# Kernel tuning notes

Hardware: AMD Instinct MI355X
Metric: run time of the kernel (lower is better)

The kernel has to match this reference:

```python
import math
import jax, jax.numpy as jnp
from jax import lax

D_MODEL = 1024
BATCH = 16
SEQ = 2048
DEPTH = 2

CTX_LEN = 256
GRID_W = 64
Q_BLOCK = 128
ROPE_THETA = 10000.0
EPS = 1e-6
HEAD_DIM = 64
N_BRANCH = 4
BRANCH_WIDTH = 4 * HEAD_DIM
MLA_HEADS = 4
MLA_Q_LORA = 192
MLA_KV_LORA = 128
MLA_NOPE = 64
MLA_ROPE = 32
MLA_V = 64
MLA_QK = MLA_NOPE + MLA_ROPE
NA_HEADS = 4
NA_ROWS = 8
NA_COLS = 16
DIFF_HEADS = 4
DIFF_DIM = 32
GQA_HEADS = 4
GQA_KV_HEADS = 2
D_FF = 4 * D_MODEL
SPLIT_SIZES = (MLA_Q_LORA, MLA_KV_LORA, MLA_ROPE,
               3 * NA_HEADS * HEAD_DIM,
               3 * DIFF_HEADS * 2 * DIFF_DIM,
               (GQA_HEADS + 2 * GQA_KV_HEADS) * HEAD_DIM,
               N_BRANCH * D_MODEL)
IN_COLS = sum(SPLIT_SIZES)


def rmsnorm(x, g):
    xf = x.astype(jnp.float32)
    y = xf * lax.rsqrt(jnp.mean(xf * xf, axis=-1, keepdims=True) + EPS)
    return (y * g.astype(jnp.float32)).astype(x.dtype)


def modulate(h, shift, scale):
    return h * (1.0 + scale) + shift


def split_last(z, sizes):
    parts, start = [], 0
    for n in sizes:
        parts.append(z[..., start:start + n])
        start += n
    return parts


def flat_heads(o):
    return o.reshape(*o.shape[:2], -1)


def rope_tables(rows, cols, rot_dim):
    n = rot_dim // 4
    inv_freq = jnp.power(ROPE_THETA, -jnp.arange(n, dtype=jnp.float32) / n)
    ang_r = rows.astype(jnp.float32)[:, None] * inv_freq
    ang_c = cols.astype(jnp.float32)[:, None] * inv_freq
    ang = jnp.concatenate([ang_r, ang_r, ang_c, ang_c], axis=-1)
    return jnp.cos(ang), jnp.sin(ang)


def apply_rope(t, cos, sin):
    shape = (cos.shape[0],) + (1,) * (t.ndim - 3) + (cos.shape[-1],)
    cos, sin = cos.reshape(shape), sin.reshape(shape)
    t1, t2, t3, t4 = jnp.split(t, 4, axis=-1)
    rot = jnp.concatenate([-t2, t1, -t4, t3], axis=-1)
    return (t * cos + rot * sin).astype(t.dtype)


def sweep_query_blocks(fn, q):
    B, S = q.shape[:2]
    nb = S // Q_BLOCK
    qb = jnp.moveaxis(q.reshape(B, nb, Q_BLOCK, *q.shape[2:]), 1, 0)
    out = lax.map(fn, qb)
    return jnp.moveaxis(out, 0, 1).reshape(B, S, *out.shape[3:])


def gqa_attention(q, k, v):
    B, _, H, d = q.shape
    n_kv = k.shape[2]
    G = H // n_kv
    scale = d ** -0.5

    def block(qb):
        qb = qb.reshape(B, Q_BLOCK, n_kv, G, d)
        s = jnp.einsum('bqngd,bknd->bngqk', qb, k).astype(jnp.float32) * scale
        p = jax.nn.softmax(s, axis=-1).astype(v.dtype)
        o = jnp.einsum('bngqk,bknd->bqngd', p, v)
        return o.reshape(B, Q_BLOCK, H, v.shape[-1])

    return sweep_query_blocks(block, q)


def mla_mixer(zl, zc, rope, g_qa, w_uq, g_kva, w_ukv, g_q, g_k, need_ctx):
    cos, sin = rope

    def queries(cq):
        q = (rmsnorm(cq, g_qa) @ w_uq).reshape(*cq.shape[:2], MLA_HEADS, MLA_QK)
        return rmsnorm(q, g_q)

    def keys_values(ckv, k_rope):
        kv = (rmsnorm(ckv, g_kva) @ w_ukv).reshape(*ckv.shape[:2], MLA_HEADS, MLA_NOPE + MLA_V)
        k_rope = jnp.broadcast_to(k_rope[:, :, None, :], (*k_rope.shape[:2], MLA_HEADS, MLA_ROPE))
        k = jnp.concatenate([kv[..., :MLA_NOPE], k_rope], axis=-1)
        return rmsnorm(k, g_k), kv[..., MLA_NOPE:]

    def rotate(t):
        return jnp.concatenate([t[..., :MLA_NOPE], apply_rope(t[..., MLA_NOPE:], cos, sin)], axis=-1)

    cq, ckv, kr = zl
    cq_c, ckv_c, kr_c = zc
    ql = rotate(queries(cq))
    kl, vl = keys_values(ckv, kr)
    kl = rotate(kl)
    k_ctx, v_ctx = keys_values(ckv_c, kr_c)
    o = gqa_attention(ql, jnp.concatenate([kl, k_ctx], axis=1), jnp.concatenate([vl, v_ctx], axis=1))
    o_c = flat_heads(gqa_attention(queries(cq_c), k_ctx, v_ctx)) if need_ctx else None
    return flat_heads(o), o_c


def na_mixer(zl, zc, g_q, g_k, rpb, need_ctx):
    def qkv(z):
        z = z.reshape(*z.shape[:2], 3, NA_HEADS, HEAD_DIM)
        return rmsnorm(z[:, :, 0], g_q), rmsnorm(z[:, :, 1], g_k), z[:, :, 2]

    ql, kl, vl = qkv(zl)
    qc, k_ctx, v_ctx = qkv(zc)
    B, S = ql.shape[:2]
    n_rows = S // GRID_W
    win_r = min(NA_ROWS, n_rows)
    win_c = NA_COLS
    n_nb = win_r * win_c
    scale = HEAD_DIM ** -0.5

    def to_grid(t):
        return t.reshape(B, n_rows, GRID_W, NA_HEADS, HEAD_DIM)

    k_grid, v_grid = to_grid(kl), to_grid(vl)
    row_start = jnp.clip(jnp.arange(n_rows) - win_r // 2, 0, n_rows - win_r)
    col = jnp.arange(GRID_W)
    col_idx = jnp.clip(col - win_c // 2, 0, GRID_W - win_c)[:, None] + jnp.arange(win_c)
    dc = col_idx - col[:, None] + (NA_COLS - 1)

    def row_block(args):
        q_row, r = args
        r0 = row_start[r]
        k_nb = jnp.take(lax.dynamic_slice_in_dim(k_grid, r0, win_r, axis=1), col_idx, axis=2)
        v_nb = jnp.take(lax.dynamic_slice_in_dim(v_grid, r0, win_r, axis=1), col_idx, axis=2)
        dr = r0 + jnp.arange(win_r) - r + (NA_ROWS - 1)
        bias = rpb[:, dr[:, None, None], dc[None, :, :]].transpose(0, 2, 1, 3)
        s_nb = jnp.einsum('bqhd,brqchd->bhqrc', q_row, k_nb).astype(jnp.float32) * scale + bias.astype(jnp.float32)
        s_ctx = jnp.einsum('bqhd,bkhd->bhqk', q_row, k_ctx).astype(jnp.float32) * scale
        p = jax.nn.softmax(jnp.concatenate([s_nb.reshape(B, NA_HEADS, GRID_W, n_nb), s_ctx], axis=-1), axis=-1)
        p = p.astype(v_nb.dtype)
        p_nb = p[..., :n_nb].reshape(B, NA_HEADS, GRID_W, win_r, win_c)
        return (jnp.einsum('bhqrc,brqchd->bqhd', p_nb, v_nb)
                + jnp.einsum('bhqk,bkhd->bqhd', p[..., n_nb:], v_ctx))

    out = lax.map(row_block, (jnp.moveaxis(to_grid(ql), 1, 0), jnp.arange(n_rows)))
    o = jnp.moveaxis(out, 0, 1).reshape(B, S, NA_HEADS * HEAD_DIM)
    o_c = flat_heads(gqa_attention(qc, k_ctx, v_ctx)) if need_ctx else None
    return o, o_c


def diff_mixer(zl, zc, rope, g_q, g_k, lq1, lk1, lq2, lk2, g_sub, lam_init, need_ctx):
    cos, sin = rope
    width = DIFF_HEADS * 2 * DIFF_DIM

    def qk(z, which, g):
        t = z[..., which * width:(which + 1) * width].reshape(*z.shape[:2], DIFF_HEADS, 2, DIFF_DIM)
        return rmsnorm(t, g)

    def vals(z):
        return z[..., 2 * width:].reshape(*z.shape[:2], DIFF_HEADS, 2 * DIFF_DIM)

    lam = (jnp.exp(jnp.sum(lq1.astype(jnp.float32) * lk1.astype(jnp.float32)))
           - jnp.exp(jnp.sum(lq2.astype(jnp.float32) * lk2.astype(jnp.float32))) + lam_init)
    scale = DIFF_DIM ** -0.5

    def attend(q, k, v):
        def block(qb):
            s = jnp.einsum('bqhmd,bkhmd->bhmqk', qb, k).astype(jnp.float32) * scale
            p = jax.nn.softmax(s, axis=-1)
            p_diff = (p[:, :, 0] - lam * p[:, :, 1]).astype(v.dtype)
            return jnp.einsum('bhqk,bkhd->bqhd', p_diff, v)
        o = rmsnorm(sweep_query_blocks(block, q), g_sub) * (1.0 - lam_init)
        return flat_heads(o)

    ql = apply_rope(qk(zl, 0, g_q), cos, sin)
    kl = apply_rope(qk(zl, 1, g_k), cos, sin)
    vl = vals(zl)
    k_ctx, v_ctx = qk(zc, 1, g_k), vals(zc)
    o = attend(ql, jnp.concatenate([kl, k_ctx], axis=1), jnp.concatenate([vl, v_ctx], axis=1))
    o_c = attend(qk(zc, 0, g_q), k_ctx, v_ctx) if need_ctx else None
    return o, o_c


def gqa_mixer(zl, zc, rope, g_q, g_k, need_ctx):
    cos, sin = rope
    nq, nkv = GQA_HEADS * HEAD_DIM, GQA_KV_HEADS * HEAD_DIM

    def qkv(z):
        q = rmsnorm(z[..., :nq].reshape(*z.shape[:2], GQA_HEADS, HEAD_DIM), g_q)
        k = rmsnorm(z[..., nq:nq + nkv].reshape(*z.shape[:2], GQA_KV_HEADS, HEAD_DIM), g_k)
        v = z[..., nq + nkv:].reshape(*z.shape[:2], GQA_KV_HEADS, HEAD_DIM)
        return q, k, v

    ql, kl, vl = qkv(zl)
    qc, k_ctx, v_ctx = qkv(zc)
    ql, kl = apply_rope(ql, cos, sin), apply_rope(kl, cos, sin)
    o = gqa_attention(ql, jnp.concatenate([kl, k_ctx], axis=1), jnp.concatenate([vl, v_ctx], axis=1))
    o_c = flat_heads(gqa_attention(qc, k_ctx, v_ctx)) if need_ctx else None
    return flat_heads(o), o_c


def merge_branches(branches, z_gate, w_branch, w_out):
    o = jnp.stack(branches, axis=2)
    proj = jnp.einsum('bsnw,nwd->bsnd', o, w_branch)
    gate = jax.nn.sigmoid(z_gate.reshape(*z_gate.shape[:2], N_BRANCH, D_MODEL))
    return jnp.sum(gate * proj, axis=2) @ w_out


def sq_relu_mlp(h, w_up, w_down):
    return jnp.square(jax.nn.relu(h @ w_up)) @ w_down


def setup_inputs(seed: int = 0) -> dict:
    key = jax.random.key(seed)
    k = jax.random.split(key, 31)
    L, D = DEPTH, D_MODEL

    def nrm(i, shape, scale):
        return scale * jax.random.normal(k[i], shape, jnp.float32)

    def gain(i, shape):
        return 1.0 + nrm(i, shape, 0.1)

    return {
        'x': nrm(0, (BATCH, SEQ, D), 1.0),
        'c': nrm(1, (BATCH, D), 1.0),
        'ctx': nrm(2, (BATCH, CTX_LEN, D), 1.0),
        'c_ctx': nrm(3, (D,), 1.0),
        'w_ada': nrm(4, (L, D, 6 * D), 0.5 * D ** -0.5),
        'b_ada': nrm(5, (L, 6 * D), 0.02),
        'g_norm1': gain(6, (L, D)),
        'g_norm2': gain(7, (L, D)),
        'w_in': nrm(8, (L, D, IN_COLS), D ** -0.5),
        'g_mla_qa': gain(9, (L, MLA_Q_LORA)),
        'w_mla_uq': nrm(10, (L, MLA_Q_LORA, MLA_HEADS * MLA_QK), MLA_Q_LORA ** -0.5),
        'g_mla_kva': gain(11, (L, MLA_KV_LORA)),
        'w_mla_ukv': nrm(12, (L, MLA_KV_LORA, MLA_HEADS * (MLA_NOPE + MLA_V)), MLA_KV_LORA ** -0.5),
        'g_mla_q': gain(13, (L, MLA_QK)),
        'g_mla_k': gain(14, (L, MLA_QK)),
        'g_na_q': gain(15, (L, HEAD_DIM)),
        'g_na_k': gain(16, (L, HEAD_DIM)),
        'na_rpb': nrm(17, (L, NA_HEADS, 2 * NA_ROWS - 1, 2 * NA_COLS - 1), 0.02),
        'g_diff_q': gain(18, (L, DIFF_DIM)),
        'g_diff_k': gain(19, (L, DIFF_DIM)),
        'diff_lq1': nrm(20, (L, DIFF_DIM), 0.1),
        'diff_lk1': nrm(21, (L, DIFF_DIM), 0.1),
        'diff_lq2': nrm(22, (L, DIFF_DIM), 0.1),
        'diff_lk2': nrm(23, (L, DIFF_DIM), 0.1),
        'g_diff_sub': gain(24, (L, 2 * DIFF_DIM)),
        'g_gqa_q': gain(25, (L, HEAD_DIM)),
        'g_gqa_k': gain(26, (L, HEAD_DIM)),
        'w_branch': nrm(27, (L, N_BRANCH, BRANCH_WIDTH, D), BRANCH_WIDTH ** -0.5),
        'w_out': nrm(28, (L, D, D), D ** -0.5),
        'w_up': nrm(29, (L, D, D_FF), D ** -0.5),
# ... rest of the reference not shown
```

## Files before the change

### kernel.hip

```cpp
#include <hip/hip_runtime.h>
#include <hip/hip_cooperative_groups.h>
#include <cstdio>
namespace cg = cooperative_groups;

typedef _Float16 half_t;
typedef __attribute__((ext_vector_type(8))) _Float16 h8;
typedef __attribute__((ext_vector_type(4))) _Float16 h4;
typedef __attribute__((ext_vector_type(4))) float f4;
typedef __attribute__((ext_vector_type(16))) float f16v;

#define DI __device__ __forceinline__
#define LAS __attribute__((address_space(3)))

constexpr int NB = 16, SEQ = 2048, CTX = 256, TOK = 2304, NTOK = NB * TOK;
constexpr float LOG2E = 1.4426950408889634f;
constexpr float EPS = 1e-6f;

constexpr int NQK = 2048;
constexpr int NVT = 768;
constexpr int ZS = 576;
constexpr size_t W_QK = 0;
constexpr size_t W_V = W_QK + (size_t)NQK * 1024;
constexpr size_t W_GATE = W_V + (size_t)NVT * 1024;
constexpr size_t W_BR = W_GATE + (size_t)4096 * 1024;
// ... 252 lines not shown
  for (int i = 0; i < 4; ++i) {
    const int col = i * 256 + lane * 4;
    const float4 gg = *(const float4*)(gam + col);
    const float4 sc = *(const float4*)(r.mod + sc_off + col);
    const float4 sh = *(const float4*)(r.mod + sh_off + col);
    h4 o;
    o[0] = (half_t)(v[i].x * rstd * gg.x * (1.f + sc.x) + sh.x);
    o[1] = (half_t)(v[i].y * rstd * gg.y * (1.f + sc.y) + sh.y);
    o[2] = (half_t)(v[i].z * rstd * gg.z * (1.f + sc.z) + sh.z);
    o[3] = (half_t)(v[i].w * rstd * gg.w * (1.f + sc.w) + sh.w);
    *(h4*)(h + (size_t)r.g * 1024 + col) = o;
  }
}
DI void phase_norm(const float* xl, const float* xc, const float* gam, const float* mods_l, int sh_off,
                   int sc_off, half_t* h, bool skip_ctx, const float* part, float* xc_store, int wv_) {
  const int tid_ = tid_opaque(wv_);
  const int wave = tid_ >> 6, lane = tid_ & 63;
  const int stride = gridDim.x * NWAVE;
  for (int g = blockIdx.x * NWAVE + wave; g < NTOK; g += 2 * stride) {
    float4 v0[4], v1[4];
    NormRow r0, r1;
    norm_load(g, xl, xc, mods_l, skip_ctx, lane, v0, r0);
    norm_load(g + stride, xl, xc, mods_l, skip_ctx, lane, v1, r1);
    norm_finish(v0, r0, gam, sh_off, sc_off, h, part, xc_store, lane);
    norm_finish(v1, r1, gam, sh_off, sc_off, h, part, xc_store, lane);
  }
}

constexpr int BK = 64, HALF = 128, HTB = HALF * BK * 2;
DI int lds_byte(int r, int c) { const int st = (r >> 4) * 2 + (c >> 5), rr = r & 15, cc = c & 31, ob = rr * 64 + cc * 2; return st * 1024 + (ob ^ (((ob >> 9) & 1) << 5)); }
DI void stage_rc(int b, int& R, int& C) { const int st = b / 1024, sb = b % 1024, swz = sb ^ (((sb >> 9) & 1) << 5); R = (st >> 1) * 16 + swz / 64; C = (st & 1) * 32 + (swz % 64) / 2; }
DI int perm32(int rho) { const int n = rho >> 4, i = rho & 15; return 8 * (i >> 2) + 4 * n + (i & 3); }

struct GUnit { const char* A; const char* B; int nt, pm, pn, aux, ks; };

DI bool tile_map(int L, int nM, int nN, int& pm, int& pn) {
  const int nwg = nM * nN;
  if (L >= nwg) return false;
  int wgid = L;
  { const int q = nwg / 8, r = nwg % 8, xcd = wgid % 8, off = wgid / 8; wgid = (xcd < r ? xcd * (q + 1) : r * (q + 1) + (xcd - r) * q) + off; }
  const int nig = 8 * nN, gid = wgid / nig, fm = gid * 8, gsz = (nM - fm) < 8 ? (nM - fm) : 8;
  pm = fm + ((wgid % nig) % gsz); pn = (wgid % nig) / gsz;
  return true;
}

template <bool PERM, class Sched, class Epi>
DI void gemm256(LAS unsigned char* lds, const Sched& S, const Epi& E, int wv_) {
  const int tid = tid_opaque(wv_), wid = __builtin_amdgcn_readfirstlane(tid >> 6), lane = tid & 63, wr = wid >> 2, wc = wid & 3, fr = lane & 15, fq = lane >> 4;
  unsigned cvA0, cvA1, cvB0, cvB1;
  { int R, C;
    stage_rc(tid * 16, R, C); cvA0 = (unsigned)R * S.lda2 + C * 2; cvB0 = (unsigned)(PERM ? ((R & ~31) + perm32(R & 31)) : R) * S.ldb2 + C * 2;
    stage_rc(tid * 16 + 8192, R, C); cvA1 = (unsigned)R * S.lda2 + C * 2; cvB1 = (unsigned)(PERM ? ((R & ~31) + perm32(R & 31)) : R) * S.ldb2 + C * 2; }
  const size_t chA = (size_t)HALF * S.lda2, chB = (size_t)HALF * S.ldb2;
  const size_t kstep = (size_t)(BK * 2);
  const unsigned ldsw = (unsigned)wid * 1024u;
  const int aoff = lds_byte(wr * 64 + fr, fq * 8), boff = lds_byte(wc * 32 + fr, fq * 8);
#define G_SA(b, h) (((b) * 2 + (h)) * HTB)
#define G_SB(b, h) ((4 + (b) * 2 + (h)) * HTB)
#define G_STAGE(bufoff, gbase, v0, v1) do { \
    __builtin_amdgcn_global_load_lds((const unsigned*)((const char*)(gbase) + (v0)), (LAS unsigned*)(lds + (bufoff) + ldsw), 16, 0, 0); \
    __builtin_amdgcn_global_load_lds((const unsigned*)((const char*)(gbase) + (v1)), (LAS unsigned*)(lds + (bufoff) + ldsw + 8192), 16, 0, 0); } while (0)
#define G_LDA(dst, b, h) do { _Pragma("unroll") for (int m = 0; m < 4; ++m) _Pragma("unroll") for (int k = 0; k < 2; ++k) dst[m][k] = *(const LAS h8*)(lds + G_SA(b, h) + aoff + m * 2048 + k * 1024); } while (0)
#define G_LDB(dst, b, h) do { _Pragma("unroll") for (int n = 0; n < 2; ++n) _Pragma("unroll") for (int k = 0; k < 2; ++k) dst[n][k] = *(const LAS h8*)(lds + G_SB(b, h) + boff + n * 2048 + k * 1024); } while (0)
#define G_MMA(ai, bj, At, Bt) do { __builtin_amdgcn_s_setprio(1); _Pragma("unroll") for (int m = 0; m < 4; ++m) _Pragma("unroll") for (int n = 0; n < 2; ++n) _Pragma("unroll") for (int k = 0; k < 2; ++k) \
    acc[ai][bj][m][n] = __builtin_amdgcn_mfma_f32_16x16x32_f16(Bt[n][k], At[m][k], acc[ai][bj][m][n], 0, 0, 0); __builtin_amdgcn_s_setprio(0); } while (0)
#define G_WAIT_V(n) asm volatile("s_waitcnt vmcnt(" #n ")" ::: "memory")
#define G_WAIT_L(n) asm volatile("s_waitcnt lgkmcnt(" #n ")" ::: "memory")
#define G_BAR __builtin_amdgcn_s_barrier()
#define G_SCHED __builtin_amdgcn_sched_barrier(0)
  GUnit cur, nxt;
  int ui = 0;
  if (!S.next(0, cur)) return;
  f4 acc[2][2][4][2];
#pragma unroll
  for (int a = 0; a < 2; ++a)
#pragma unroll
    for (int b = 0; b < 2; ++b)
#pragma unroll
      for (int m = 0; m < 4; ++m)
#pragma unroll
        for (int n = 0; n < 2; ++n) acc[a][b][m][n] = f4{0.f, 0.f, 0.f, 0.f};
  h8 At[4][2], B0[2][2], B1[2][2];
  const char* cA = cur.A;
  const char* cB = cur.B;
  G_STAGE(G_SB(0, 0), cB, cvB0, cvB1); G_STAGE(G_SA(0, 0), cA, cvA0, cvA1); G_STAGE(G_SB(0, 1), cB + chB, cvB0, cvB1); G_STAGE(G_SA(0, 1), cA + chA, cvA0, cvA1);
  if (wr == 1) G_BAR;
  G_WAIT_V(4); G_BAR;
  G_STAGE(G_SB(1, 0), cB + kstep, cvB0, cvB1); G_STAGE(G_SA(1, 0), cA + kstep, cvA0, cvA1); G_STAGE(G_SB(1, 1), cB + chB + kstep, cvB0, cvB1);
  G_WAIT_V(6); G_BAR;
  for (;;) {
    const bool has_next = S.next(ui + 1, nxt);
    const char* nA = has_next ? nxt.A : cA;
    const char* nB = has_next ? nxt.B : cB;
    int nt = cur.nt;
    asm volatile("" : "+s"(nt));
    for (int t = 0; t < nt; t += 2) {
      const bool last = (t == nt - 2);
      const char* a1 = cA + (size_t)(t + 1) * kstep;
      const char* a2 = last ? nA : cA + (size_t)(t + 2) * kstep;
      const char* b2 = last ? nB : cB + (size_t)(t + 2) * kstep;
      const char* a3 = a2 + kstep;
      const char* b3 = b2 + kstep;
      G_LDB(B0, 0, 0); G_SCHED; G_LDA(At, 0, 0); G_STAGE(G_SA(1, 1), a1 + chA, cvA0, cvA1);
      G_WAIT_L(8); G_BAR; G_WAIT_L(0); G_MMA(0, 0, At, B0); G_BAR; G_SCHED;
      G_LDB(B1, 0, 1); G_STAGE(G_SB(0, 0), b2, cvB0, cvB1);
      G_BAR; G_WAIT_L(0); G_MMA(0, 1, At, B1); G_BAR;
      G_LDA(At, 0, 1); G_STAGE(G_SA(0, 0), a2, cvA0, cvA1);
      G_BAR; G_WAIT_L(0); G_MMA(1, 0, At, B0); G_BAR; G_SCHED;
      G_STAGE(G_SB(0, 1), b2 + chB, cvB0, cvB1);
      G_WAIT_V(6); G_BAR; G_MMA(1, 1, At, B1); G_BAR;
      G_LDB(B0, 1, 0); G_SCHED; G_LDA(At, 1, 0); G_STAGE(G_SA(0, 1), a2 + chA, cvA0, cvA1);
      G_WAIT_L(8); G_BAR; G_WAIT_L(0); G_MMA(0, 0, At, B0); G_BAR; G_SCHED;
      G_LDB(B1, 1, 1); G_STAGE(G_SB(1, 0), b3, cvB0, cvB1);
      G_BAR; G_WAIT_L(0); G_MMA(0, 1, At, B1); G_BAR;
      G_LDA(At, 1, 1); G_STAGE(G_SA(1, 0), a3, cvA0, cvA1);
      G_BAR; G_WAIT_L(0); G_MMA(1, 0, At, B0); G_BAR; G_SCHED;
      G_STAGE(G_SB(1, 1), b3 + chB, cvB0, cvB1);
      G_WAIT_V(6); G_BAR; G_MMA(1, 1, At, B1); G_BAR;
    }
    E(acc, cur, wr, wc, fr, fq);
    if (!has_next) break;
#pragma unroll
    for (int a = 0; a < 2; ++a)
#pragma unroll
      for (int b = 0; b < 2; ++b)
#pragma unroll
        for (int m = 0; m < 4; ++m)
#pragma unroll
          for (int n = 0; n < 2; ++n) acc[a][b][m][n] = f4{0.f, 0.f, 0.f, 0.f};
    cur = nxt; cA = nA; cB = nB; ++ui;
  }
  G_WAIT_V(0);
  if (wr == 0) G_BAR;
  G_BAR;
#undef G_SA
#undef G_SB
#undef G_STAGE
#undef G_LDA
#undef G_LDB
#undef G_MMA
#undef G_WAIT_V
#undef G_WAIT_L
#undef G_BAR
#undef G_SCHED
}

DI h8 pack8(const f4& a, const f4& b) {
  h8 o;
  o[0] = (half_t)a[0]; o[1] = (half_t)a[1]; o[2] = (half_t)a[2]; o[3] = (half_t)a[3];
  o[4] = (half_t)b[0]; o[5] = (half_t)b[1]; o[6] = (half_t)b[2]; o[7] = (half_t)b[3];
  return o;
}
DI int row0_of(int pm, int mode) { return mode == 0 ? pm * 256 : (mode == 1 ? (pm >> 3) * TOK + (pm & 7) * 256 : pm * TOK + SEQ); }

struct SchedInproj {
  const half_t* hbuf; const half_t* Wl; int G, c;
  static constexpr unsigned lda2 = 2048, ldb2 = 2048;
  DI bool next(int i, GUnit& u) const {
    const int L = i * G + c;
    u.nt = 16;
    if (L < 144 * 8) {
      tile_map(L, 144, 8, u.pm, u.pn);
      u.A = (const char*)(hbuf + (size_t)u.pm * 256 * 1024); u.B = (const char*)(Wl + W_QK + (size_t)u.pn * 256 * 1024); u.aux = 0;
      return true;
    }
    if (!tile_map(L - 144 * 8, 3, 144, u.pm, u.pn)) return false;
    u.A = (const char*)(Wl + W_V + (size_t)u.pm * 256 * 1024); u.B = (const char*)(hbuf + (size_t)u.pn * 256 * 1024); u.aux = 1;
    return true;
  }
};
struct EpiInproj {
  half_t* big;
  DI void operator()(const f4 (&acc)[2][2][4][2], const GUnit& u, int wr, int wc, int fr, int fq) const {
    if (u.aux == 0) {
      const int g0 = u.pm * 256, b = g0 / TOK, t0 = g0 - b * TOK + wr * 64;
#pragma unroll
      for (int bj = 0; bj < 2; ++bj) {
        const int cb = u.pn * 256 + bj * 128 + wc * 32;
        half_t* ptr; int ts;
        if (cb < 576) { ptr = big + B_ZMLA + (size_t)b * TOK * ZS + cb; ts = ZS; }
        else if (cb < 1088) { const int c = cb - 576, part = c >> 8, hh = (c >> 6) & 3; ptr = big + (part ? B_KNA : B_QNA) + (size_t)(b * 4 + hh) * TOK * 64 + (c & 63); ts = 64; }
        else if (cb < 1600) { const int c = cb - 1088, part = c >> 8, hm = (c >> 5) & 7; ptr = big + (part ? B_KDF : B_QDF) + (size_t)(b * 8 + hm) * TOK * 32; ts = 32; }
        else if (cb < 1856) { const int c = cb - 1600; ptr = big + B_QG + (size_t)(b * 4 + (c >> 6)) * TOK * 64 + (c & 63); ts = 64; }
        else if (cb < 1984) { const int c = cb - 1856; ptr = big + B_KG + (size_t)(b * 2 + (c >> 6)) * TOK * 64 + (c & 63); ts = 64; }
        else continue;
        const unsigned lo = (unsigned)(fr * ts + 8 * fq) * 2u;
        char* rb = (char*)(ptr + (size_t)t0 * ts);
#pragma unroll
        for (int ai = 0; ai < 2; ++ai)
#pragma unroll
          for (int m = 0; m < 4; ++m)
            *(h8*)(rb + (size_t)((ai * 128 + m * 16) * ts) * 2 + lo) = pack8(acc[ai][bj][m][0], acc[ai][bj][m][1]);
      }
    } else {
      const int g0 = u.pn * 256, b = g0 / TOK, t0 = g0 - b * TOK;
      const int nh = (u.pm == 2) ? 2 : 4;
      char* vt = (char*)(big + (u.pm == 0 ? B_VTNA : (u.pm == 1 ? B_VTDF : B_VTG)) + (size_t)b * nh * 64 * TOK + (size_t)(wr * 64) * TOK + t0 + wc * 32);
      const unsigned lo = (unsigned)(fr * TOK + 8 * fq) * 2u;
#pragma unroll
      for (int ai = 0; ai < 2; ++ai) {
        if (u.pm == 2 && ai == 1) continue;
#pragma unroll
        for (int m = 0; m < 4; ++m)
#pragma unroll
          for (int bj = 0; bj < 2; ++bj)
            *(h8*)(vt + ((size_t)(ai * 128 + m * 16) * TOK + bj * 128) * 2 + lo) = pack8(acc[ai][bj][m][0], acc[ai][bj][m][1]);
      }
    }
  }
};

struct SchedMlaQK {
  const half_t* Wl; const half_t* zmla; int G, c;
  static constexpr unsigned lda2 = ZS * 2, ldb2 = 512;
  DI bool next(int i, GUnit& u) const {
    const int L = i * G + c;
    u.nt = 4;
    if (L < 288) {
      tile_map(L, 144, 2, u.pm, u.pn);
      u.A = (const char*)(zmla + (size_t)u.pm * 256 * ZS);
      u.B = (const char*)(Wl + W_UQ + (size_t)u.pn * 256 * 256); u.aux = 0;
      return true;
    }
    if (L < 432) {
      u.pm = L - 288; u.pn = 0;
      u.A = (const char*)(zmla + 256 + (size_t)u.pm * 256 * ZS);
      u.B = (const char*)(Wl + W_UK); u.aux = 1;
      return true;
    }
    return false;
  }
};
struct SchedMlaV {
  const half_t* Wl; const half_t* zmla; int G, c;
  static constexpr unsigned lda2 = 512, ldb2 = ZS * 2;
  DI bool next(int i, GUnit& u) const {
    const int L = i * G + c;
    if (L >= 144) return false;
    u.nt = 4; u.pm = 0; u.pn = L;
    u.A = (const char*)(Wl + W_UV);
    u.B = (const char*)(zmla + 256 + (size_t)u.pn * 256 * ZS); u.aux = 2;
    return true;
  }
};
struct EpiMla {
  half_t* big;
  DI void operator()(const f4 (&acc)[2][2][4][2], const GUnit& u, int wr, int wc, int fr, int fq) const {
    if (u.aux < 2) {
      const int g0 = u.pm * 256, b = g0 / TOK, t0 = g0 - b * TOK + wr * 64;
      const unsigned lo = (unsigned)(fr * 96 + 8 * fq) * 2u;
#pragma unroll
      for (int bj = 0; bj < 2; ++bj) {
        const int cb = u.pn * 256 + bj * 128 + wc * 32;
        half_t* ptr;
        if (u.aux == 0) {
          if (cb >= 384) continue;
          const int hh = cb / 96, dd = cb - hh * 96;
          ptr = big + B_QM + (size_t)(b * 4 + hh) * TOK * 96 + dd;
        } else {
          ptr = big + B_KM + (size_t)(b * 4 + (cb >> 6)) * TOK * 96 + (cb & 63);
        }
        char* rb = (char*)(ptr + (size_t)t0 * 96);
#pragma unroll
        for (int ai = 0; ai < 2; ++ai)
#pragma unroll
          for (int m = 0; m < 4; ++m)
            *(h8*)(rb + (size_t)((ai * 128 + m * 16) * 96) * 2 + lo) = pack8(acc[ai][bj][m][0], acc[ai][bj][m][1]);
      }
    } else {
      const int g0 = u.pn * 256, b = g0 / TOK, t0 = g0 - b * TOK;
      char* vt = (char*)(big + B_VTM + (size_t)b * 4 * 64 * TOK + (size_t)(wr * 64) * TOK + t0 + wc * 32);
      const unsigned lo = (unsigned)(fr * TOK + 8 * fq) * 2u;
#pragma unroll
      for (int ai = 0; ai < 2; ++ai)
#pragma unroll
        for (int m = 0; m < 4; ++m)
#pragma unroll
          for (int bj = 0; bj < 2; ++bj)
            *(h8*)(vt + ((size_t)(ai * 128 + m * 16) * TOK + bj * 128) * 2 + lo) = pack8(acc[ai][bj][m][0], acc[ai][bj][m][1]);
    }
  }
};

struct SchedRows {
  const half_t* A; const half_t* B; int K, nM, nN, G, c; int mode; unsigned lda2, ldb2;
  DI bool next(int i, GUnit& u) const {
    if (!tile_map(i * G + c, nM, nN, u.pm, u.pn)) return false;
    u.A = (const char*)(A + (size_t)row0_of(u.pm, mode) * K); u.B = (const char*)(B + (size_t)u.pn * 256 * K);
    u.nt = K >> 6; u.aux = 0;
    return true;
  }
};
struct SchedResid {
  const half_t* A; const half_t* B; int K, nN, nctx, G, c; unsigned lda2, ldb2;
  DI bool next(int i, GUnit& u) const {
    const int L = i * G + c, nfull = 128 * nN;
    if (L < nfull) {
      tile_map(L, 128, nN, u.pm, u.pn);
      u.A = (const char*)(A + (size_t)row0_of(u.pm, 1) * K); u.B = (const char*)(B + (size_t)u.pn * 256 * K);
      u.nt = K >> 6; u.aux = 0;
      return true;
    }
    const int L2 = L - nfull;
    if (L2 >= nctx * nN * 4) return false;
    const int ks = L2 & 3, t = L2 >> 2;
    u.pm = t / nN; u.pn = t - u.pm * nN;
    const int kq = K >> 2;
    u.A = (const char*)(A + (size_t)row0_of(u.pm, 2) * K + ks * kq); u.B = (const char*)(B + (size_t)u.pn * 256 * K + ks * kq);
    u.nt = kq >> 6; u.aux = 1; u.ks = ks;
    return true;
  }
};
struct EpiResid {
  const float* xl_src; float* xl_dst; float* part; const float* mods_l; int gt_off;
  DI void operator()(const f4 (&acc)[2][2][4][2], const GUnit& u, int wr, int wc, int fr, int fq) const {
    const bool isctx = u.aux == 1;
    const int g0 = row0_of(u.pm, isctx ? 2 : 1), b = g0 / TOK, t0 = g0 - b * TOK;
    const int col0 = u.pn * 256 + wc * 32;
    const size_t rowoff = (size_t)(wr * 64) * 1024 + col0;
    const char* src = (const char*)(xl_src + ((size_t)b * SEQ + (isctx ? 0 : t0)) * 1024 + rowoff);
    char* dst = (char*)(xl_dst + ((size_t)b * SEQ + (isctx ? 0 : t0)) * 1024 + rowoff);
    const char* gt = (const char*)(mods_l + (size_t)(isctx ? 16 : b) * 6144 + gt_off + col0);
    const unsigned lo = (unsigned)(fr * 1024 + 4 * fq) * 4u, glo = (unsigned)(4 * fq) * 4u;
    f4 gv[2][2];
#pragma unroll
    for (int bj = 0; bj < 2; ++bj)
// ... 360 lines not shown
          const float rstd = rsqrtf(ss * (1.f / 64.f) + EPS) * one_m_li;
#pragma unroll
          for (int dvt = 0; dvt < 2; ++dvt)
#pragma unroll
            for (int i = 0; i < 16; ++i) {
              const int dv = dvt * 32 + (i & 3) + 8 * (i >> 2) + 4 * h;
              O[dvt][qg][i] *= rstd * p->g_diff_sub[l * 64 + dv];
            }
        }
        if (active) store_o<2>(O, orow + 2 * 256, lane);
      } else if (mixer == 1) {
        attn_wg<96, false, 2>(big + B_QM + (size_t)(b * 4 + hh) * TOK * 96, big + B_KM + (size_t)(b * 4 + hh) * TOK * 96,
                              big + B_VTM + (size_t)(b * 4 + hh) * 64 * TOK, q0, active, s0, n0t, 0, 0, nullptr, 0, smem, tid_m, O);
        if (active) store_o<2>(O, orow + 0 * 256, lane);
      } else if (mixer == 2) {
        const int kv = hh >> 1;
        attn_wg<64, false, 2>(big + B_QG + (size_t)(b * 4 + hh) * TOK * 64, big + B_KG + (size_t)(b * 2 + kv) * TOK * 64,
                              big + B_VTG + (size_t)(b * 2 + kv) * 64 * TOK, q0, active, s0, n0t, 0, 0, nullptr, 0, smem, tid_m, O);
        if (active) store_o<2>(O, orow + 3 * 256, lane);
      } else {
        const int rq = q0 >> 6;
        const int rq0 = qb * 8;
        const int rlo = min(max(rq0 - 4, 0), 24), rhi = min(max(rq0 + 7 - 4, 0), 24) + 8;
        const int seg0s = rlo * 64, seg0n = qctx ? 0 : (rhi - rlo);
        attn_wg<64, true, 2>(big + B_QNA + (size_t)(b * 4 + hh) * TOK * 64, big + B_KNA + (size_t)(b * 4 + hh) * TOK * 64,
                             big + B_VTNA + (size_t)(b * 4 + hh) * 64 * TOK, q0, active, seg0s, seg0n, SEQ, 4,
                             p->na_rpb + (size_t)(l * 4 + hh) * 15 * 31, rq, smem, tid_m, O);
        if (active) store_o<2>(O, orow + 1 * 256, lane);
      }
    }
  }
}

struct SchedGate {
  const half_t* hbuf; const half_t* Wl; int pm0, cnt, G, c, mode;
  static constexpr unsigned lda2 = 2048, ldb2 = 2048;
  DI bool next(int i, GUnit& u) const {
    int pm, pn;
    if (!tile_map(i * G + c, cnt, 16, pm, pn)) return false;
    u.pm = pm0 + pm; u.pn = pn; u.nt = 16; u.aux = 0;
    u.A = (const char*)(hbuf + (size_t)row0_of(u.pm, mode) * 1024); u.B = (const char*)(Wl + W_GATE + (size_t)pn * 256 * 1024);
    return true;
  }
};
struct EpiGate {
  half_t* gb; int pm0;
  DI void operator()(const f4 (&acc)[2][2][4][2], const GUnit& u, int wr, int wc, int fr, int fq) const {
    char* rb = (char*)(gb + (size_t)((u.pm - pm0) * 256 + wr * 64) * 4096 + u.pn * 256 + wc * 32);
    const unsigned lo = (unsigned)(fr * 4096 + 8 * fq) * 2u;
#pragma unroll
    for (int ai = 0; ai < 2; ++ai)
#pragma unroll
      for (int m = 0; m < 4; ++m)
#pragma unroll
        for (int bj = 0; bj < 2; ++bj) {
          f4 a = acc[ai][bj][m][0], c = acc[ai][bj][m][1];
#pragma unroll
          for (int j = 0; j < 4; ++j) { a[j] = __builtin_amdgcn_rcpf(1.f + __expf(-a[j])); c[j] = __builtin_amdgcn_rcpf(1.f + __expf(-c[j])); }
          *(h8*)(rb + ((size_t)(ai * 128 + m * 16) * 4096 + bj * 128) * 2 + lo) = pack8(a, c);
        }
  }
};
struct SchedProj {
  const half_t* obuf; const half_t* Wl; int pm0, cnt, G, c, mode;
  static constexpr unsigned lda2 = 2048, ldb2 = 512;
  DI bool next(int i, GUnit& u) const {
    int pm, pn;
    if (!tile_map((i >> 2) * G + c, cnt, 4, pm, pn)) return false;
    const int br = i & 3;
    u.pm = pm0 + pm; u.pn = pn; u.nt = 4; u.aux = br;
    u.A = (const char*)(obuf + (size_t)row0_of(u.pm, mode) * 1024 + br * 256);
    u.B = (const char*)(Wl + W_BR + (size_t)(br * 1024 + pn * 256) * 256);
    return true;
  }
};
struct EpiProj {
  const half_t* gb; half_t* mbuf; int pm0, mode;
  DI void operator()(const f4 (&acc)[2][2][4][2], const GUnit& u, int wr, int wc, int fr, int fq) const {
    const int br = u.aux;
    const char* gp = (const char*)(gb + (size_t)((u.pm - pm0) * 256 + wr * 64) * 4096 + br * 1024 + u.pn * 256 + wc * 32);
    char* mp = (char*)(mbuf + (size_t)(row0_of(u.pm, mode) + wr * 64) * 1024 + u.pn * 256 + wc * 32);
    const unsigned glo = (unsigned)(fr * 4096 + 8 * fq) * 2u, mlo = (unsigned)(fr * 1024 + 8 * fq) * 2u;
#pragma unroll
    for (int ai = 0; ai < 2; ++ai) {
      h8 gq[4][2], mq[4][2];
#pragma unroll
      for (int m = 0; m < 4; ++m)
#pragma unroll
        for (int bj = 0; bj < 2; ++bj) gq[m][bj] = *(const h8*)(gp + ((size_t)(ai * 128 + m * 16) * 4096 + bj * 128) * 2 + glo);
      if (br > 0) {
#pragma unroll
        for (int m = 0; m < 4; ++m)
#pragma unroll
          for (int bj = 0; bj < 2; ++bj) mq[m][bj] = *(const h8*)(mp + ((size_t)(ai * 128 + m * 16) * 1024 + bj * 128) * 2 + mlo);
      }
#pragma unroll
      for (int m = 0; m < 4; ++m)
#pragma unroll
        for (int bj = 0; bj < 2; ++bj) {
          f4 a = acc[ai][bj][m][0], c = acc[ai][bj][m][1];
#pragma unroll
          for (int j = 0; j < 4; ++j) { a[j] *= (float)gq[m][bj][j]; c[j] *= (float)gq[m][bj][4 + j]; }
          if (br > 0) {
#pragma unroll
            for (int j = 0; j < 4; ++j) { a[j] += (float)mq[m][bj][j]; c[j] += (float)mq[m][bj][4 + j]; }
          }
          *(h8*)(mp + ((size_t)(ai * 128 + m * 16) * 1024 + bj * 128) * 2 + mlo) = pack8(a, c);
        }
    }
  }
};

__global__ void __launch_bounds__(NTHR) hybrid_block_megakernel(Params p) {
  __shared__ __attribute__((aligned(16))) char smem[SMEM_BYTES];
  char* ws = kp()->ws;
  if (ws == nullptr) cg::this_grid().sync();
  half_t* W = (half_t*)(ws + OFF_W);
  float* mods = (float*)(ws + OFF_MOD);
  float* xc = (float*)(ws + OFF_XC);
  half_t* hbuf = (half_t*)(ws + OFF_H);
  half_t* big = (half_t*)(ws + OFF_BIG);
  float* part = (float*)(ws + OFF_PART);
  LAS unsigned char* lds = (LAS unsigned char*)smem;
  const int G = gridDim.x, cblk = blockIdx.x;

  const int wv_ = __builtin_amdgcn_readfirstlane((int)threadIdx.x >> 6);
  volatile LAS unsigned* st = (volatile LAS unsigned*)(lds + GEMM_LDS);
  if (threadIdx.x < 4) st[threadIdx.x] = 0u;
  __syncthreads();
  xcd_barrier_post((unsigned*)(ws + OFF_BAR), wv_);

  phase_mods(mods, smem, wv_);
  {
    int base = 0;
    float* tile = (float*)smem;
    for (int l = 0; l < 2; ++l) {
      half_t* Wl = W + (size_t)l * W_LAYER;
      const float* win = kp()->w_in + (size_t)l * 1024 * 6496;
      tconv_job(win, 6496, 0, 1024, 1024, 192, 256, Wl + W_QK, base, tile, wv_);
      tconv_job(win, 6496, 192, 1024, 1024, 128, 256, Wl + W_QK + (size_t)256 * 1024, base, tile, wv_);
      tconv_job(win, 6496, 320, 1024, 1024, 32, 64, Wl + W_QK + (size_t)512 * 1024, base, tile, wv_);
      tconv_job(win, 6496, 352, 1024, 1024, 256, 256, Wl + W_QK + (size_t)576 * 1024, base, tile, wv_);
// ... 2 lines not shown
      tconv_job(win, 6496, 1376, 1024, 1024, 256, 256, Wl + W_QK + (size_t)1344 * 1024, base, tile, wv_);
      tconv_job(win, 6496, 1888, 1024, 1024, 256, 256, Wl + W_QK + (size_t)1600 * 1024, base, tile, wv_);
      tconv_job(win, 6496, 2144, 1024, 1024, 128, 192, Wl + W_QK + (size_t)1856 * 1024, base, tile, wv_);
      tconv_job(win, 6496, 864, 1024, 1024, 256, 256, Wl + W_V, base, tile, wv_);
      tconv_job(win, 6496, 1632, 1024, 1024, 256, 256, Wl + W_V + (size_t)256 * 1024, base, tile, wv_);
      tconv_job(win, 6496, 2272, 1024, 1024, 128, 256, Wl + W_V + (size_t)512 * 1024, base, tile, wv_);
      tconv_job(win, 6496, 2400, 1024, 1024, 4096, 4096, Wl + W_GATE, base, tile, wv_);
      for (int br = 0; br < 4; ++br)
        tconv_job(kp()->w_branch + ((size_t)l * 4 + br) * 256 * 1024, 1024, 0, 256, 256, 1024, 1024, Wl + W_BR + (size_t)br * 1024 * 256, base, tile, wv_);
      tconv_job(kp()->w_out + (size_t)l * 1024 * 1024, 1024, 0, 1024, 1024, 1024, 1024, Wl + W_OUT, base, tile, wv_);
      tconv_job(kp()->w_up + (size_t)l * 1024 * 4096, 4096, 0, 1024, 1024, 4096, 4096, Wl + W_UP, base, tile, wv_);
      tconv_job(kp()->w_down + (size_t)l * 4096 * 1024, 1024, 0, 4096, 4096, 1024, 1024, Wl + W_DOWN, base, tile, wv_);
      tconv_job(kp()->w_mla_uq + (size_t)l * 192 * 384, 384, 0, 256, 192, 384, 512, Wl + W_UQ, base, tile, wv_);
      for (int hh = 0; hh < 4; ++hh) {
        tconv_job(kp()->w_mla_ukv + (size_t)l * 128 * 512, 512, hh * 128, 256, 128, 64, 64, Wl + W_UK + (size_t)hh * 64 * 256, base, tile, wv_);
        tconv_job(kp()->w_mla_ukv + (size_t)l * 128 * 512, 512, hh * 128 + 64, 256, 128, 64, 64, Wl + W_UV + (size_t)hh * 64 * 256, base, tile, wv_);
      }
    }
  }
  xcd_barrier(ws, lds, wv_);

  for (int l = 0; l < 2; ++l) {
    const bool need_ctx = (l == 0);
    const bool skip_ctx = !need_ctx;
    const half_t* Wl = W + (size_t)l * W_LAYER;
    const float* mods_l = mods + (size_t)l * 17 * 6144;
    const float* xl_src = (l == 0) ? kp()->x : kp()->out;
    const float* xc_src = (l == 0) ? kp()->ctx : xc;
    const int nrt = skip_ctx ? 128 : 144;

    phase_norm(xl_src, xc_src, kp()->g_norm1 + l * 1024, mods_l, 0, 1024, hbuf, false, (l == 1) ? part : nullptr, nullptr, wv_);
    xcd_barrier(ws, lds, wv_);
    {
      SchedInproj S{hbuf, Wl, G, cblk};
      EpiInproj E{big};
      gemm256<true>(lds, S, E, wv_);
    }
    xcd_barrier(ws, lds, wv_);
    {
      build_rope_tables((float2*)smem, wv_);
      half_t* zmla = big + B_ZMLA;
      norm_rows<192, 32, 0, false>(zmla, ZS, NTOK, kp()->g_mla_qa + l * 192, 1.f, nullptr, (const float2*)smem, wv_);
      norm_rows<128, 16, 0, false>(zmla + 256, ZS, NTOK, kp()->g_mla_kva + l * 128, 1.f, nullptr, (const float2*)smem, wv_);
      norm_rows<64, 8, 0, false>(big + B_QNA, 64, NTOK * 4, kp()->g_na_q + l * 64, 0.125f * LOG2E, nullptr, (const float2*)smem, wv_);
      norm_rows<64, 8, 0, false>(big + B_KNA, 64, NTOK * 4, kp()->g_na_k + l * 64, 1.f, nullptr, (const float2*)smem, wv_);
      norm_rows<32, 4, 32, false>(big + B_QDF, 32, NTOK * 8, kp()->g_diff_q + l * 32, 0.17677669529663687f * LOG2E, nullptr, (const float2*)smem, wv_);
      norm_rows<32, 4, 32, false>(big + B_KDF, 32, NTOK * 8, kp()->g_diff_k + l * 32, 1.f, nullptr, (const float2*)smem, wv_);
      norm_rows<64, 8, 64, false>(big + B_QG, 64, NTOK * 4, kp()->g_gqa_q + l * 64, 0.125f * LOG2E, nullptr, (const float2*)smem, wv_);
      norm_rows<64, 8, 64, false>(big + B_KG, 64, NTOK * 2, kp()->g_gqa_k + l * 64, 1.f, nullptr, (const float2*)smem, wv_);
    }
    xcd_barrier(ws, lds, wv_);
    {
      SchedMlaQK S{Wl, big + B_ZMLA, G, cblk};
      EpiMla E{big};
      gemm256<true>(lds, S, E, wv_);
      SchedMlaV S2{Wl, big + B_ZMLA, G, cblk};
      gemm256<true>(lds, S2, E, wv_);
    }
    xcd_barrier(ws, lds, wv_);
    build_rope_tables((float2*)smem, wv_);
    norm_rows<96, 16, 32, false>(big + B_QM, 96, NTOK * 4, kp()->g_mla_q + l * 96, 0.10206207261596575f * LOG2E, nullptr, (const float2*)smem, wv_);
    norm_rows<96, 16, 32, true>(big + B_KM, 96, NTOK * 4, kp()->g_mla_k + l * 96, 1.f, big + B_ZMLA, (const float2*)smem, wv_);
    xcd_barrier(ws, lds, wv_);
    phase_attn(l, big, need_ctx, smem, wv_);
    xcd_barrier(ws, lds, wv_);
    {
      const int nsp = need_ctx ? 3 : 2;
      for (int j = 0; j < nsp; ++j) {
        const int mode = (j < 2) ? 1 : 2, pm0 = (j < 2) ? j * 64 : 0, cnt = (j < 2) ? 64 : 16;
        {
          SchedGate S{hbuf, Wl, pm0, cnt, G, cblk, mode};
          EpiGate E{big + B_G0, pm0};
          gemm256<true>(lds, S, E, wv_);
        }
        xcd_barrier(ws, lds, wv_);
        {
          SchedProj S{big + B_O, Wl, pm0, cnt, G, cblk, mode};
          EpiProj E{big + B_G0, big + B_M, pm0, mode};
          gemm256<true>(lds, S, E, wv_);
        }
        xcd_barrier(ws, lds, wv_);
      }
    }
    {
      SchedResid S{big + B_M, Wl + W_OUT, 1024, 4, need_ctx ? 16 : 0, G, cblk, 2048u, 2048u};
      EpiResid E{xl_src, kp()->out, part, mods_l, 2048};
      gemm256<false>(lds, S, E, wv_);
    }
    xcd_barrier(ws, lds, wv_);
    phase_norm(kp()->out, xc_src, kp()->g_norm2 + l * 1024, mods_l, 3072, 4096, hbuf, skip_ctx, need_ctx ? part : nullptr, need_ctx ? xc : nullptr, wv_);
    xcd_barrier(ws, lds, wv_);
    {
      SchedRows S{hbuf, Wl + W_UP, 1024, nrt, 16, G, cblk, skip_ctx ? 1 : 0, 2048u, 2048u};
      EpiUp E{big + B_U, skip_ctx ? 1 : 0};
      gemm256<true>(lds, S, E, wv_);
    }
    xcd_barrier(ws, lds, wv_);
    {
      SchedResid S{big + B_U, Wl + W_DOWN, 4096, 4, need_ctx ? 16 : 0, G, cblk, 8192u, 8192u};
      EpiResid E{kp()->out, kp()->out, part, mods_l, 5120};
      gemm256<false>(lds, S, E, wv_);
    }
    if (l == 0) xcd_barrier(ws, lds, wv_);
  }
}

extern "C" void kernel_launch(void* const* d_in, const int* in_sizes, int n_in, void* d_out, int out_size, void* d_ws,
                              size_t ws_size, hipStream_t stream) {
  static int grid_blocks = 0;
  if (!grid_blocks) {
    int dev = 0, cus = 0, per_cu = 0;
    (void)hipGetDevice(&dev);
    (void)hipDeviceGetAttribute(&cus, hipDeviceAttributeMultiprocessorCount, dev);
    (void)hipOccupancyMaxActiveBlocksPerMultiprocessor(&per_cu, hybrid_block_megakernel, NTHR, 0);
    if (per_cu < 1) fprintf(stderr, "occupancy query returned %d\n", per_cu);
    grid_blocks = cus;
  }
  if (ws_size < WS_NEED) fprintf(stderr, "workspace too small: %zu < %zu\n", ws_size, (size_t)WS_NEED);
  (void)hipMemsetAsync((char*)d_ws + OFF_BAR, 0, XCD_BAR_WORDS * 4, stream);
  Params p{};
  const float** pf = (const float**)&p;
  for (int i = 0; i < 31; ++i) pf[i] = (const float*)d_in[i];
  p.out = (float*)d_out;
  p.ws = (char*)d_ws;
  void* args[] = {&p};
  hipError_t e = hipLaunchCooperativeKernel((void*)hybrid_block_megakernel, dim3(grid_blocks), dim3(NTHR), args, 0, stream);
  if (e != hipSuccess) fprintf(stderr, "cooperative launch failed: %s (grid %d)\n", hipGetErrorString(e), grid_blocks);
}
```

Measured before the change: 4.854 ms.

## Chain branch projections in accumulators with gate-ratio rescaling instead of read-modify-write

Branch projection tiles now keep accumulators live across the four branches. Before each next branch accumulates, the running sum is multiplied by a precomputed gate ratio g_br/g_{br+1}, and only the last branch writes to the merge buffer, which removes the per-branch read-modify-write of the merged output. The gate GEMM is re-laid so each tile computes all four branches' gates for the same columns, clamps the sigmoid away from zero, and stores ratios. This adds numerical risk from dividing by small gates in fp16, and depends on the projection scheduler visiting the four branches of a tile consecutively.

```diff
diff --git a/kernel.hip b/kernel.hip
--- a/kernel.hip
+++ b/kernel.hip
@@ -308,6 +308,11 @@
 DI void stage_rc(int b, int& R, int& C) { const int st = b / 1024, sb = b % 1024, swz = sb ^ (((sb >> 9) & 1) << 5); R = (st >> 1) * 16 + swz / 64; C = (st & 1) * 32 + (swz % 64) / 2; }
 DI int perm32(int rho) { const int n = rho >> 4, i = rho & 15; return 8 * (i >> 2) + 4 * n + (i & 3); }
 
+struct SchedBase {
+  static DI int bmap(bool perm, int R) { return perm ? ((R & ~31) + perm32(R & 31)) : R; }
+  static constexpr int BHALF = 128;
+  static constexpr bool CHAIN = false;
+};
 struct GUnit { const char* A; const char* B; int nt, pm, pn, aux, ks; };
 
 DI bool tile_map(int L, int nM, int nN, int& pm, int& pn) {
@@ -325,9 +330,9 @@
   const int tid = tid_opaque(wv_), wid = __builtin_amdgcn_readfirstlane(tid >> 6), lane = tid & 63, wr = wid >> 2, wc = wid & 3, fr = lane & 15, fq = lane >> 4;
   unsigned cvA0, cvA1, cvB0, cvB1;
   { int R, C;
-    stage_rc(tid * 16, R, C); cvA0 = (unsigned)R * S.lda2 + C * 2; cvB0 = (unsigned)(PERM ? ((R & ~31) + perm32(R & 31)) : R) * S.ldb2 + C * 2;
-    stage_rc(tid * 16 + 8192, R, C); cvA1 = (unsigned)R * S.lda2 + C * 2; cvB1 = (unsigned)(PERM ? ((R & ~31) + perm32(R & 31)) : R) * S.ldb2 + C * 2; }
-  const size_t chA = (size_t)HALF * S.lda2, chB = (size_t)HALF * S.ldb2;
+    stage_rc(tid * 16, R, C); cvA0 = (unsigned)R * S.lda2 + C * 2; cvB0 = (unsigned)Sched::bmap(PERM, R) * S.ldb2 + C * 2;
+    stage_rc(tid * 16 + 8192, R, C); cvA1 = (unsigned)R * S.lda2 + C * 2; cvB1 = (unsigned)Sched::bmap(PERM, R) * S.ldb2 + C * 2; }
+  const size_t chA = (size_t)HALF * S.lda2, chB = (size_t)Sched::BHALF * S.ldb2;
   const size_t kstep = (size_t)(BK * 2);
   const unsigned ldsw = (unsigned)wid * 1024u;
   const int aoff = lds_byte(wr * 64 + fr, fq * 8), boff = lds_byte(wc * 32 + fr, fq * 8);
@@ -394,16 +399,19 @@
       G_STAGE(G_SB(1, 1), b3 + chB, cvB0, cvB1);
       G_WAIT_V(6); G_BAR; G_MMA(1, 1, At, B1); G_BAR;
     }
-    E(acc, cur, wr, wc, fr, fq);
+    bool keep = false;
+    if constexpr (Sched::CHAIN) keep = E(acc, cur, wr, wc, fr, fq); else E(acc, cur, wr, wc, fr, fq);
     if (!has_next) break;
-#pragma unroll
-    for (int a = 0; a < 2; ++a)
-#pragma unroll
-      for (int b = 0; b < 2; ++b)
-#pragma unroll
-        for (int m = 0; m < 4; ++m)
-#pragma unroll
-          for (int n = 0; n < 2; ++n) acc[a][b][m][n] = f4{0.f, 0.f, 0.f, 0.f};
+    if (!keep) {
+#pragma unroll
+      for (int a = 0; a < 2; ++a)
+#pragma unroll
+        for (int b = 0; b < 2; ++b)
+#pragma unroll
+          for (int m = 0; m < 4; ++m)
+#pragma unroll
+            for (int n = 0; n < 2; ++n) acc[a][b][m][n] = f4{0.f, 0.f, 0.f, 0.f};
+    }
     cur = nxt; cA = nA; cB = nB; ++ui;
   }
   G_WAIT_V(0);
@@ -429,7 +437,7 @@
 }
 DI int row0_of(int pm, int mode) { return mode == 0 ? pm * 256 : (mode == 1 ? (pm >> 3) * TOK + (pm & 7) * 256 : pm * TOK + SEQ); }
 
-struct SchedInproj {
+struct SchedInproj : SchedBase {
   const half_t* hbuf; const half_t* Wl; int G, c;
   static constexpr unsigned lda2 = 2048, ldb2 = 2048;
   DI bool next(int i, GUnit& u) const {
@@ -486,7 +494,7 @@
   }
 };
 
-struct SchedMlaQK {
+struct SchedMlaQK : SchedBase {
   const half_t* Wl; const half_t* zmla; int G, c;
   static constexpr unsigned lda2 = ZS * 2, ldb2 = 512;
   DI bool next(int i, GUnit& u) const {
@@ -507,7 +515,7 @@
     return false;
   }
 };
-struct SchedMlaV {
+struct SchedMlaV : SchedBase {
   const half_t* Wl; const half_t* zmla; int G, c;
   static constexpr unsigned lda2 = 512, ldb2 = ZS * 2;
   DI bool next(int i, GUnit& u) const {
@@ -558,7 +566,7 @@
   }
 };
 
-struct SchedRows {
+struct SchedRows : SchedBase {
   const half_t* A; const half_t* B; int K, nM, nN, G, c; int mode; unsigned lda2, ldb2;
   DI bool next(int i, GUnit& u) const {
     if (!tile_map(i * G + c, nM, nN, u.pm, u.pn)) return false;
@@ -567,7 +575,7 @@
     return true;
   }
 };
-struct SchedResid {
+struct SchedResid : SchedBase {
   const half_t* A; const half_t* B; int K, nN, nctx, G, c; unsigned lda2, ldb2;
   DI bool next(int i, GUnit& u) const {
     const int L = i * G + c, nfull = 128 * nN;
@@ -994,38 +1002,48 @@
   }
 }
 
-struct SchedGate {
+struct SchedGate : SchedBase {
   const half_t* hbuf; const half_t* Wl; int pm0, cnt, G, c, mode;
   static constexpr unsigned lda2 = 2048, ldb2 = 2048;
+  static DI int bmap(bool, int R) { return ((R >> 4) & 1) * 1024 + (R >> 5) * 16 + (R & 15); }
+  static constexpr int BHALF = 2048;
   DI bool next(int i, GUnit& u) const {
     int pm, pn;
     if (!tile_map(i * G + c, cnt, 16, pm, pn)) return false;
     u.pm = pm0 + pm; u.pn = pn; u.nt = 16; u.aux = 0;
-    u.A = (const char*)(hbuf + (size_t)row0_of(u.pm, mode) * 1024); u.B = (const char*)(Wl + W_GATE + (size_t)pn * 256 * 1024);
+    u.A = (const char*)(hbuf + (size_t)row0_of(u.pm, mode) * 1024); u.B = (const char*)(Wl + W_GATE + (size_t)pn * 64 * 1024);
     return true;
   }
 };
+DI float gate_clamped(float x) { return fmaxf(__builtin_amdgcn_rcpf(1.f + __expf(-x)), 6.103515625e-05f); }
 struct EpiGate {
   half_t* gb; int pm0;
   DI void operator()(const f4 (&acc)[2][2][4][2], const GUnit& u, int wr, int wc, int fr, int fq) const {
-    char* rb = (char*)(gb + (size_t)((u.pm - pm0) * 256 + wr * 64) * 4096 + u.pn * 256 + wc * 32);
-    const unsigned lo = (unsigned)(fr * 4096 + 8 * fq) * 2u;
+    char* rb = (char*)(gb + (size_t)((u.pm - pm0) * 256 + wr * 64) * 4096 + u.pn * 64 + wc * 16);
+    const unsigned lo = (unsigned)(fr * 4096 + 4 * fq) * 2u;
 #pragma unroll
     for (int ai = 0; ai < 2; ++ai)
 #pragma unroll
-      for (int m = 0; m < 4; ++m)
-#pragma unroll
-        for (int bj = 0; bj < 2; ++bj) {
-          f4 a = acc[ai][bj][m][0], c = acc[ai][bj][m][1];
-#pragma unroll
-          for (int j = 0; j < 4; ++j) { a[j] = __builtin_amdgcn_rcpf(1.f + __expf(-a[j])); c[j] = __builtin_amdgcn_rcpf(1.f + __expf(-c[j])); }
-          *(h8*)(rb + ((size_t)(ai * 128 + m * 16) * 4096 + bj * 128) * 2 + lo) = pack8(a, c);
+      for (int m = 0; m < 4; ++m) {
+        f4 gq[4];
+#pragma unroll
+        for (int br = 0; br < 4; ++br)
+#pragma unroll
+          for (int j = 0; j < 4; ++j) gq[br][j] = gate_clamped(acc[ai][br >> 1][m][br & 1][j]);
+#pragma unroll
+        for (int br = 0; br < 4; ++br) {
+          h4 o;
+#pragma unroll
+          for (int j = 0; j < 4; ++j) o[j] = (half_t)(br < 3 ? gq[br][j] * __builtin_amdgcn_rcpf(gq[br + 1][j]) : gq[3][j]);
+          *(h4*)(rb + ((size_t)(ai * 128 + m * 16) * 4096 + br * 1024) * 2 + lo) = o;
         }
-  }
-};
-struct SchedProj {
+      }
+  }
+};
+struct SchedProj : SchedBase {
   const half_t* obuf; const half_t* Wl; int pm0, cnt, G, c, mode;
   static constexpr unsigned lda2 = 2048, ldb2 = 512;
+  static constexpr bool CHAIN = true;
   DI bool next(int i, GUnit& u) const {
     int pm, pn;
     if (!tile_map((i >> 2) * G + c, cnt, 4, pm, pn)) return false;
@@ -1038,38 +1056,36 @@
 };
 struct EpiProj {
   const half_t* gb; half_t* mbuf; int pm0, mode;
-  DI void operator()(const f4 (&acc)[2][2][4][2], const GUnit& u, int wr, int wc, int fr, int fq) const {
+  DI bool operator()(f4 (&acc)[2][2][4][2], const GUnit& u, int wr, int wc, int fr, int fq) const {
     const int br = u.aux;
     const char* gp = (const char*)(gb + (size_t)((u.pm - pm0) * 256 + wr * 64) * 4096 + br * 1024 + u.pn * 256 + wc * 32);
+    const unsigned glo = (unsigned)(fr * 4096 + 8 * fq) * 2u;
+    h8 gq[2][4][2];
+#pragma unroll
+    for (int ai = 0; ai < 2; ++ai)
+#pragma unroll
+      for (int m = 0; m < 4; ++m)
+#pragma unroll
+        for (int bj = 0; bj < 2; ++bj) gq[ai][m][bj] = *(const h8*)(gp + ((size_t)(ai * 128 + m * 16) * 4096 + bj * 128) * 2 + glo);
+#pragma unroll
+    for (int ai = 0; ai < 2; ++ai)
+#pragma unroll
+      for (int m = 0; m < 4; ++m)
+#pragma unroll
+        for (int bj = 0; bj < 2; ++bj)
+#pragma unroll
+          for (int j = 0; j < 4; ++j) { acc[ai][bj][m][0][j] *= (float)gq[ai][m][bj][j]; acc[ai][bj][m][1][j] *= (float)gq[ai][m][bj][4 + j]; }
+    if (br < 3) return true;
     char* mp = (char*)(mbuf + (size_t)(row0_of(u.pm, mode) + wr * 64) * 1024 + u.pn * 256 + wc * 32);
-    const unsigned glo = (unsigned)(fr * 4096 + 8 * fq) * 2u, mlo = (unsigned)(fr * 1024 + 8 * fq) * 2u;
-#pragma unroll
-    for (int ai = 0; ai < 2; ++ai) {
-      h8 gq[4][2], mq[4][2];
+    const unsigned mlo = (unsigned)(fr * 1024 + 8 * fq) * 2u;
+#pragma unroll
+    for (int ai = 0; ai < 2; ++ai)
 #pragma unroll
       for (int m = 0; m < 4; ++m)
 #pragma unroll
-        for (int bj = 0; bj < 2; ++bj) gq[m][bj] = *(const h8*)(gp + ((size_t)(ai * 128 + m * 16) * 4096 + bj * 128) * 2 + glo);
-      if (br > 0) {
-#pragma unroll
-        for (int m = 0; m < 4; ++m)
-#pragma unroll
-          for (int bj = 0; bj < 2; ++bj) mq[m][bj] = *(const h8*)(mp + ((size_t)(ai * 128 + m * 16) * 1024 + bj * 128) * 2 + mlo);
-      }
-#pragma unroll
-      for (int m = 0; m < 4; ++m)
-#pragma unroll
-        for (int bj = 0; bj < 2; ++bj) {
-          f4 a = acc[ai][bj][m][0], c = acc[ai][bj][m][1];
-#pragma unroll
-          for (int j = 0; j < 4; ++j) { a[j] *= (float)gq[m][bj][j]; c[j] *= (float)gq[m][bj][4 + j]; }
-          if (br > 0) {
-#pragma unroll
-            for (int j = 0; j < 4; ++j) { a[j] += (float)mq[m][bj][j]; c[j] += (float)mq[m][bj][4 + j]; }
-          }
-          *(h8*)(mp + ((size_t)(ai * 128 + m * 16) * 1024 + bj * 128) * 2 + mlo) = pack8(a, c);
-        }
-    }
+        for (int bj = 0; bj < 2; ++bj)
+          *(h8*)(mp + ((size_t)(ai * 128 + m * 16) * 1024 + bj * 128) * 2 + mlo) = pack8(acc[ai][bj][m][0], acc[ai][bj][m][1]);
+    return false;
   }
 };
 
@@ -1138,7 +1154,7 @@
     phase_norm(xl_src, xc_src, kp()->g_norm1 + l * 1024, mods_l, 0, 1024, hbuf, false, (l == 1) ? part : nullptr, nullptr, wv_);
     xcd_barrier(ws, lds, wv_);
     {
-      SchedInproj S{hbuf, Wl, G, cblk};
+      SchedInproj S{{}, hbuf, Wl, G, cblk};
       EpiInproj E{big};
       gemm256<true>(lds, S, E, wv_);
     }
@@ -1157,10 +1173,10 @@
     }
     xcd_barrier(ws, lds, wv_);
     {
-      SchedMlaQK S{Wl, big + B_ZMLA, G, cblk};
+      SchedMlaQK S{{}, Wl, big + B_ZMLA, G, cblk};
       EpiMla E{big};
       gemm256<true>(lds, S, E, wv_);
-      SchedMlaV S2{Wl, big + B_ZMLA, G, cblk};
+      SchedMlaV S2{{}, Wl, big + B_ZMLA, G, cblk};
       gemm256<true>(lds, S2, E, wv_);
     }
     xcd_barrier(ws, lds, wv_);
@@ -1175,13 +1191,13 @@
       for (int j = 0; j < nsp; ++j) {
         const int mode = (j < 2) ? 1 : 2, pm0 = (j < 2) ? j * 64 : 0, cnt = (j < 2) ? 64 : 16;
         {
-          SchedGate S{hbuf, Wl, pm0, cnt, G, cblk, mode};
+          SchedGate S{{}, hbuf, Wl, pm0, cnt, G, cblk, mode};
           EpiGate E{big + B_G0, pm0};
-          gemm256<true>(lds, S, E, wv_);
+          gemm256<false>(lds, S, E, wv_);
         }
         xcd_barrier(ws, lds, wv_);
         {
-          SchedProj S{big + B_O, Wl, pm0, cnt, G, cblk, mode};
+          SchedProj S{{}, big + B_O, Wl, pm0, cnt, G, cblk, mode};
           EpiProj E{big + B_G0, big + B_M, pm0, mode};
           gemm256<true>(lds, S, E, wv_);
         }
@@ -1189,7 +1205,7 @@
       }
     }
     {
-      SchedResid S{big + B_M, Wl + W_OUT, 1024, 4, need_ctx ? 16 : 0, G, cblk, 2048u, 2048u};
+      SchedResid S{{}, big + B_M, Wl + W_OUT, 1024, 4, need_ctx ? 16 : 0, G, cblk, 2048u, 2048u};
       EpiResid E{xl_src, kp()->out, part, mods_l, 2048};
       gemm256<false>(lds, S, E, wv_);
     }
@@ -1197,13 +1213,13 @@
     phase_norm(kp()->out, xc_src, kp()->g_norm2 + l * 1024, mods_l, 3072, 4096, hbuf, skip_ctx, need_ctx ? part : nullptr, need_ctx ? xc : nullptr, wv_);
     xcd_barrier(ws, lds, wv_);
     {
-      SchedRows S{hbuf, Wl + W_UP, 1024, nrt, 16, G, cblk, skip_ctx ? 1 : 0, 2048u, 2048u};
+      SchedRows S{{}, hbuf, Wl + W_UP, 1024, nrt, 16, G, cblk, skip_ctx ? 1 : 0, 2048u, 2048u};
       EpiUp E{big + B_U, skip_ctx ? 1 : 0};
       gemm256<true>(lds, S, E, wv_);
     }
     xcd_barrier(ws, lds, wv_);
     {
-      SchedResid S{big + B_U, Wl + W_DOWN, 4096, 4, need_ctx ? 16 : 0, G, cblk, 8192u, 8192u};
+      SchedResid S{{}, big + B_U, Wl + W_DOWN, 4096, 4, need_ctx ? 16 : 0, G, cblk, 8192u, 8192u};
       EpiResid E{kp()->out, kp()->out, part, mods_l, 5120};
       gemm256<false>(lds, S, E, wv_);
     }
```

New measurement: 4.772 ms. Within noise of the previous version (-1.7%).
